# Optimization experiments

Measured on AMD Instinct MI355X. Metric: run time of the kernel, lower is better.

Reference implementation:

```python
"""Hybrid interleaved decoder trunk: 4 residual layers alternating two causal token mixers.

Layer i uses mixer (i mod 2): even layers use gated linear attention (GLA, chunked form,
low-rank data-dependent per-channel decay); odd layers use MoBA block-sparse softmax attention
(blocks of 256 keys, per-query top-3 fully-past blocks by q . mean(k) plus its own causal block,
QK-RMSNorm and full-head-dim rotary). Every mixer is followed by a dense squared-ReLU MLP.
Every sub-layer is pre-RMSNorm'd and adaLN-modulated (shift, scale, gate) from a per-sequence
conditioning vector c.

Inputs:  x (BATCH, SEQ, D_MODEL) f32, c (BATCH, D_MODEL) f32, positions (BATCH, SEQ) int32,
         plus per-layer parameters.
Output:  (BATCH, SEQ, D_MODEL)
"""
import jax, jax.numpy as jnp
from jax import lax
import numpy as np

D_MODEL = 1024
BATCH = 1
SEQ = 16384
DEPTH = 4

N_MIXERS = 2
EPS = 1e-6
GLA_HEADS = 4
GLA_DK = D_MODEL // 2 // GLA_HEADS
GLA_DV = D_MODEL // GLA_HEADS
GLA_GATE_RANK = 16
GLA_GATE_NORM = 16.0
GLA_CHUNK = 64
GLA_IN = 2 * GLA_HEADS * GLA_DK + 2 * GLA_HEADS * GLA_DV + GLA_GATE_RANK
MOBA_HEADS = 8
MOBA_HD = D_MODEL // MOBA_HEADS
MOBA_BLOCK = 256
MOBA_TOPK = 3
MOBA_QCHUNK = 64
MOBA_IN = 3 * MOBA_HEADS * MOBA_HD
ROPE_THETA = 10000.0
D_FF = 4 * D_MODEL
N_GLA_LAYERS = (DEPTH + 1) // 2
N_MOBA_LAYERS = DEPTH // 2


def rms_norm(t, g):
    tf = t.astype(jnp.float32)
    y = tf * lax.rsqrt(jnp.mean(tf * tf, axis=-1, keepdims=True) + EPS)
    return (y * g.astype(jnp.float32)).astype(t.dtype)


def rope(t, positions):
    half = t.shape[-1] // 2
    inv_freq = ROPE_THETA ** (-jnp.arange(half, dtype=jnp.float32) / half)
    ang = positions.astype(jnp.float32)[..., None] * inv_freq
    cos = jnp.cos(ang)[:, :, None, :]
    sin = jnp.sin(ang)[:, :, None, :]
    t1, t2 = t[..., :half], t[..., half:]
    return jnp.concatenate([t1 * cos - t2 * sin, t2 * cos + t1 * sin], axis=-1)


def gla_mixer(h, w_in, w_gate_up, b_gate, onorm_g, w_out):
    """Chunked gated linear attention: S_t = diag(a_t) S_{t-1} + k_t v_t^T, o_t = q_t S_t."""
    B, S, _ = h.shape
    H, DK, DV, L = GLA_HEADS, GLA_DK, GLA_DV, GLA_CHUNK
    NC = S // L
    f32 = jnp.float32
    splits = np.cumsum([H * DK, H * DK, H * DV, H * DV]).tolist()
    q, k, v, r, glr = jnp.split(h @ w_in, splits, axis=-1)
    g = jax.nn.log_sigmoid((glr @ w_gate_up + b_gate).astype(f32)) / GLA_GATE_NORM
    q = q.astype(f32).reshape(B, NC, L, H, DK) * (DK ** -0.5)
    k = k.astype(f32).reshape(B, NC, L, H, DK)
    v = v.astype(f32).reshape(B, NC, L, H, DV)
    G = jnp.cumsum(g.reshape(B, NC, L, H, DK), axis=2)
    G_last = G[:, :, -1]
    q_dec = q * jnp.exp(G)
    k_inv = k * jnp.exp(-G)
    causal = jnp.tril(jnp.ones((L, L), dtype=bool))
    A = jnp.where(causal, jnp.einsum('bnihd,bnjhd->bnhij', q_dec, k_inv), 0.0)
    o_intra = jnp.einsum('bnhij,bnjhv->bnihv', A, v)
    k_tail = k * jnp.exp(G_last[:, :, None] - G)
    U = jnp.einsum('bnjhd,bnjhv->bnhdv', k_tail, v)
    decay = jnp.exp(G_last)

    def step(state, inp):
        a, u = inp
        return a[..., None] * state + u, state

    _, states = lax.scan(step, jnp.zeros((B, H, DK, DV), f32),
                         (jnp.moveaxis(decay, 1, 0), jnp.moveaxis(U, 1, 0)))
    states = jnp.moveaxis(states, 0, 1)
    o_inter = jnp.einsum('bnihd,bnhdv->bnihv', q_dec, states)
    o = (o_intra + o_inter).reshape(B, S, H, DV)
    o = rms_norm(o, onorm_g).reshape(B, S, H * DV) * jax.nn.silu(r.astype(f32))
    return o.astype(h.dtype) @ w_out


def moba_mixer(h, positions, w_in, q_norm_g, k_norm_g, w_out):
    """MoBA: each query attends to its own block (causal) plus top-k fully-past blocks."""
    B, S, _ = h.shape
    H, HD, BS, C = MOBA_HEADS, MOBA_HD, MOBA_BLOCK, MOBA_QCHUNK
    f32 = jnp.float32
    q, k, v = jnp.split(h @ w_in, 3, axis=-1)
    q = rope(rms_norm(q.reshape(B, S, H, HD).astype(f32), q_norm_g), positions)
    k = rope(rms_norm(k.reshape(B, S, H, HD).astype(f32), k_norm_g), positions)
    v = v.reshape(B, S, H, HD).astype(f32)
    NB = -(-S // BS)
    Sp = NB * BS
    pad = ((0, 0), (0, Sp - S), (0, 0), (0, 0))
    q, k, v = jnp.pad(q, pad), jnp.pad(k, pad), jnp.pad(v, pad)
    k_blocks = k.reshape(B, NB, BS, H, HD).transpose(0, 3, 1, 2, 4)
    v_blocks = v.reshape(B, NB, BS, H, HD).transpose(0, 3, 1, 2, 4)
    k_mean = jnp.mean(k_blocks, axis=3)
    gate = jnp.einsum('bshd,bhnd->bshn', q, k_mean)
    own_blk = jnp.arange(Sp) // BS
    past = jnp.arange(NB)[None, :] < own_blk[:, None]
    gate = jnp.where(past[None, :, None, :], gate, -jnp.inf)
    topk = min(MOBA_TOPK, NB)
    _, sel = lax.top_k(gate, topk)
    valid = sel < own_blk[None, :, None, None]

    NQ = Sp // C

    def chunkify(t):
        return jnp.moveaxis(t.reshape(B, NQ, C, *t.shape[2:]), 1, 0)

    scale = HD ** -0.5
    b_idx = jnp.arange(B)[:, None, None, None]
    h_idx = jnp.arange(H)[None, None, :, None]
    q_off = jnp.arange(C)
    k_off = jnp.arange(BS)

    def attend(args):
        ci, qc, sc, vc = args
        s0 = ci * C
        start = (s0 // BS) * BS
        k_own = lax.dynamic_slice_in_dim(k, start, BS, axis=1)
        v_own = lax.dynamic_slice_in_dim(v, start, BS, axis=1)
        kg = k_blocks[b_idx, h_idx, sc]
        vg = v_blocks[b_idx, h_idx, sc]
        s_sel = jnp.einsum('bchd,bchjkd->bchjk', qc, kg) * scale
        s_sel = jnp.where(vc[..., None], s_sel, -jnp.inf).reshape(B, C, H, topk * BS)
        s_own = jnp.einsum('bchd,bkhd->bchk', qc, k_own) * scale
        causal = (start + k_off)[None, :] <= (s0 + q_off)[:, None]
        s_own = jnp.where(causal[None, :, None, :], s_own, -jnp.inf)
        p = jax.nn.softmax(jnp.concatenate([s_sel, s_own], axis=-1), axis=-1)
        p_sel = p[..., :topk * BS].reshape(B, C, H, topk, BS)
        p_own = p[..., topk * BS:]
        return (jnp.einsum('bchjk,bchjkd->bchd', p_sel, vg)
                + jnp.einsum('bchk,bkhd->bchd', p_own, v_own))

    out = lax.map(attend, (jnp.arange(NQ), chunkify(q), chunkify(sel), chunkify(valid)))
    out = jnp.moveaxis(out, 0, 1).reshape(B, Sp, H * HD)[:, :S]
    return out.astype(h.dtype) @ w_out


def sq_relu_mlp(h, w1, w2):
    return jnp.square(jax.nn.relu(h @ w1)) @ w2


def setup_inputs(seed: int = 0) -> dict:
    key = jax.random.key(seed)
    ks = jax.random.split(key, 20)
    D = D_MODEL
    nrm = lambda k, shape, fan_in: jax.random.normal(k, shape, jnp.float32) * (fan_in ** -0.5)
    x = jax.random.normal(ks[0], (BATCH, SEQ, D), jnp.float32)
    c = jax.random.normal(ks[1], (BATCH, D), jnp.float32)
    positions = jnp.broadcast_to(jnp.arange(SEQ, dtype=jnp.int32), (BATCH, SEQ))
    return {
        "x": x,
        "c": c,
        "positions": positions,
        "ada_w": nrm(ks[2], (DEPTH, D, 6 * D), D),
        "ada_b": 0.01 * jax.random.normal(ks[3], (DEPTH, 6 * D), jnp.float32),
        "norm_mix_g": 1.0 + 0.05 * jax.random.normal(ks[4], (DEPTH, D), jnp.float32),
        "norm_mlp_g": 1.0 + 0.05 * jax.random.normal(ks[5], (DEPTH, D), jnp.float32),
        "gla_w_in": nrm(ks[6], (N_GLA_LAYERS, D, GLA_IN), D),
        "gla_w_gate_up": nrm(ks[7], (N_GLA_LAYERS, GLA_GATE_RANK, GLA_HEADS * GLA_DK), GLA_GATE_RANK),
        "gla_b_gate": 0.01 * jax.random.normal(ks[8], (N_GLA_LAYERS, GLA_HEADS * GLA_DK), jnp.float32),
        "gla_onorm_g": 1.0 + 0.05 * jax.random.normal(ks[9], (N_GLA_LAYERS, GLA_DV), jnp.float32),
        "gla_w_out": nrm(ks[10], (N_GLA_LAYERS, GLA_HEADS * GLA_DV, D), GLA_HEADS * GLA_DV),
        "moba_w_in": nrm(ks[11], (N_MOBA_LAYERS, D, MOBA_IN), D),
        "moba_q_norm_g": 1.0 + 0.05 * jax.random.normal(ks[12], (N_MOBA_LAYERS, MOBA_HD), jnp.float32),
        "moba_k_norm_g": 1.0 + 0.05 * jax.random.normal(ks[13], (N_MOBA_LAYERS, MOBA_HD), jnp.float32),
        "moba_w_out": nrm(ks[14], (N_MOBA_LAYERS, MOBA_HEADS * MOBA_HD, D), MOBA_HEADS * MOBA_HD),
        "mlp_w1": nrm(ks[15], (DEPTH, D, D_FF), D),
        "mlp_w2": nrm(ks[16], (DEPTH, D_FF, D), D_FF),
    }


def reference(x, c, positions, ada_w, ada_b, norm_mix_g, norm_mlp_g,
              gla_w_in, gla_w_gate_up, gla_b_gate, gla_onorm_g, gla_w_out,
              moba_w_in, moba_q_norm_g, moba_k_norm_g, moba_w_out,
              mlp_w1, mlp_w2):
    c_act = jax.nn.silu(c)
    for i in range(DEPTH):
        mod = (c_act @ ada_w[i] + ada_b[i])[:, None, :]
        sh1, sc1, g1, sh2, sc2, g2 = jnp.split(mod, 6, axis=-1)
        h = rms_norm(x, norm_mix_g[i]) * (1 + sc1) + sh1
        j = i // N_MIXERS
        if i % N_MIXERS == 0:
            y = gla_mixer(h, gla_w_in[j], gla_w_gate_up[j], gla_b_gate[j],
                          gla_onorm_g[j], gla_w_out[j])
        else:
            y = moba_mixer(h, positions, moba_w_in[j], moba_q_norm_g[j],
                           moba_k_norm_g[j], moba_w_out[j])
        x = x + g1 * y
        h = rms_norm(x, norm_mlp_g[i]) * (1 + sc2) + sh2
        x = x + g2 * sq_relu_mlp(h, mlp_w1[i], mlp_w2[i])
    return x
```

## Files before the change

kernel.hip:

```cpp
#include <hip/hip_runtime.h>
#include <hip/hip_cooperative_groups.h>
#include <cstdio>
#include <cstdint>
#include <cmath>
namespace cg = cooperative_groups;
constexpr int D = 1024, S = 16384, DEPTH = 4, DFF = 4096;
constexpr int GLA_IN = 3088, MB_IN = 3072;
constexpr float EPS = 1e-6f;
#ifndef PROBE
#define PROBE 0
#endif
#ifndef TCAT
#define TCAT 0
#endif
#ifndef TBLK
#define TBLK 0
#endif
#define LAS __attribute__((address_space(3)))
#define GAS __attribute__((address_space(1)))
typedef unsigned short bf16_t;
typedef short bf16x8 __attribute__((ext_vector_type(8)));
typedef short s16x4 __attribute__((ext_vector_type(4)));
typedef float f32x4 __attribute__((ext_vector_type(4)));
typedef float f32x16 __attribute__((ext_vector_type(16)));
// ... 316 lines not shown
__device__ __forceinline__ void xcd_barrier(const XcdBarrier& b) {
    asm volatile("s_waitcnt vmcnt(0)" ::: "memory");
    __syncthreads();
    if (threadIdx.x == 0) {
        unsigned* bar = b.bar; asm volatile("" : "+s"(bar));
        __builtin_amdgcn_s_waitcnt(0);
        unsigned nloc = b.st[0], nx = b.st[1];
        if (nloc == 0u) { xcd_barrier_complete(bar, b.x, nloc, nx); b.st[0] = nloc; b.st[1] = nx; }
        const unsigned old = xb_add(&bar[XB_XSUB(b.x)], 1u);
        const unsigned gen = old / nloc;
        if (old + 1u == (gen + 1u) * nloc) {
            __builtin_amdgcn_fence(__ATOMIC_RELEASE, "agent");
            asm volatile("s_waitcnt vmcnt(0)" ::: "memory");
            const unsigned og = xb_add(&bar[XB_TOP], 1u);
            const unsigned tg = og / nx;
            if (og + 1u == (tg + 1u) * nx) xb_add(&bar[XB_TOPGEN], 1u);
            else XB_SPIN(xb_ld(&bar[XB_TOPGEN]) == tg, bar);
            __builtin_amdgcn_fence(__ATOMIC_ACQUIRE, "agent");
            xb_add(&bar[XB_XGEN(b.x)], 1u);
            asm volatile("s_waitcnt vmcnt(0)" ::: "memory");
        } else {
            XB_SPIN(xb_ld(&bar[XB_XGEN(b.x)]) == gen, bar);
            __builtin_amdgcn_fence(__ATOMIC_ACQUIRE, "agent");
            asm volatile("s_waitcnt vmcnt(0)" ::: "memory");
        }
    }
    __syncthreads();
}
constexpr int NWAVES = 8, NTHR = 512;
constexpr int LDS_BYTES = 147456;
constexpr int RING_BYTES = 131072;
constexpr int MISC_OFF = LDS_BYTES - 256;
constexpr size_t MiB = 1u << 20;
constexpr size_t WS_CTL = 0, CTL_ZERO_BYTES = 1 * MiB;
constexpr size_t WS_MOD = 1 * MiB;
constexpr size_t WS_COS = 2 * MiB, WS_SIN = 6 * MiB;
constexpr size_t WS_WGIN = 10 * MiB;
constexpr size_t WS_WGLR = 22 * MiB;
constexpr size_t WS_WGOUT = 23 * MiB;
constexpr size_t WS_WMIN = 27 * MiB;
constexpr size_t WS_WMOUT = 39 * MiB;
constexpr size_t WS_W1 = 43 * MiB;
constexpr size_t WS_W2 = 75 * MiB;
constexpr size_t WS_H = 107 * MiB;
constexpr size_t WS_MIX = 139 * MiB;
constexpr size_t WS_QKV = 171 * MiB;
constexpr size_t WS_AUX = 267 * MiB;
constexpr size_t WS_HID = 171 * MiB;
constexpr size_t WS_END = 363 * MiB;
constexpr size_t WS_SBUF = WS_AUX;
constexpr size_t WS_GLR = WS_AUX + 32 * MiB;
constexpr size_t WS_DG = WS_AUX + 33 * MiB;
constexpr size_t WS_XB = WS_AUX + 64 * MiB;
constexpr size_t WS_KMEAN = WS_H;
constexpr size_t WS_LPART = WS_H + 1 * MiB;
constexpr size_t WS_LIST = WS_H + 4 * MiB;
constexpr int CW_BAR = 4096;
constexpr int CW_MCNT = 16384;
constexpr int CW_TMO = 0;
constexpr int CW_SEAM = 32768, SEAM_BANK = 64 * 64;
constexpr size_t WS_XBUF = WS_MOD + 512 * 1024;
struct Frame {
    LAS unsigned char* lds;
    int tid, lane, wave, vcu, G;
};
__device__ __forceinline__ Frame opaque(const Frame& F0) { Frame F = F0; int t = F0.tid; asm volatile("" : "+v"(t)); F.tid = t; F.lane = t & 63; F.wave = __builtin_amdgcn_readfirstlane(t >> 6); return F; }
__device__ __forceinline__ float wave_sum(float v) {
#pragma unroll
    for (int o = 1; o < 64; o <<= 1) v += __shfl_xor(v, o);
    return v;
}
__device__ __forceinline__ float silu_f(float x) { return x / (1.f + __expf(-x)); }
__device__ __forceinline__ void sincos_acc(double ang, float& s, float& c) {
    const double n = rint(ang * 0.15915494309189535);
    double r = fma(-n, 6.283185307179586, ang); r = fma(-n, 2.4492935982947064e-16, r);
    const double x = r * 0.25, x2 = x * x;
    const double sn = x * (1.0 + x2 * (-1.0 / 6 + x2 * (1.0 / 120 + x2 * (-1.0 / 5040 + x2 * (1.0 / 362880 + x2 * (-1.0 / 39916800 + x2 * (1.0 / 6227020800.0)))))));
    const double cs = 1.0 + x2 * (-0.5 + x2 * (1.0 / 24 + x2 * (-1.0 / 720 + x2 * (1.0 / 40320 + x2 * (-1.0 / 3628800 + x2 * (1.0 / 479001600 + x2 * (-1.0 / 87178291200.0)))))));
    const double s2 = 2 * sn * cs, c2 = 1 - 2 * sn * sn;
    s = (float)(2 * s2 * c2); c = (float)(1 - 2 * s2 * s2);
}
constexpr int TR_SCR = 64 * 65 * 4;
struct TrItem { const float* W; int ld, n_off, n_cnt, K; bf16_t* WT; int item; };
__device__ __forceinline__ void tr_load(const TrItem& t, int lane, f32x4 (&v)[16]) {
    const int nblk = (t.n_cnt + 63) >> 6, kb = t.item / nblk, nb = t.item - kb * nblk, k0 = 64 * kb, n0 = 64 * nb;
    const int c4 = (lane & 15) * 4, kr = lane >> 4;
    const bool ok = (n0 + c4) < t.n_cnt;
#pragma unroll
    for (int i = 0; i < 16; ++i) v[i] = ok ? *(const f32x4*)(t.W + (size_t)(k0 + 4 * i + kr) * t.ld + t.n_off + n0 + c4) : (f32x4){0.f, 0.f, 0.f, 0.f};
}
__device__ __forceinline__ void tr_store(const TrItem& t, int lane, const f32x4 (&v)[16], LAS float* scr) {
    const int nblk = (t.n_cnt + 63) >> 6, kb = t.item / nblk, nb = t.item - kb * nblk, k0 = 64 * kb, n0 = 64 * nb;
    const int c4 = (lane & 15) * 4, kr = lane >> 4;
#pragma unroll
    for (int i = 0; i < 16; ++i) { LAS float* s = scr + (4 * i + kr) * 65 + c4; s[0] = v[i].x; s[1] = v[i].y; s[2] = v[i].z; s[3] = v[i].w; }
    asm volatile("s_waitcnt lgkmcnt(0)" ::: "memory");
    const int c = lane & 7;
#pragma unroll
    for (int j = 0; j < 8; ++j) { const int n = (lane >> 3) + 8 * j; const LAS float* s = scr + (8 * c) * 65 + n;
        u32x4 o; o.x = cvtpk(s[0 * 65], s[1 * 65]); o.y = cvtpk(s[2 * 65], s[3 * 65]); o.z = cvtpk(s[4 * 65], s[5 * 65]); o.w = cvtpk(s[6 * 65], s[7 * 65]);
        if (n0 + n < t.n_cnt) *(u32x4*)(t.WT + (size_t)(n0 + n) * t.K + k0 + 8 * c) = o; }
    asm volatile("s_waitcnt lgkmcnt(0)" ::: "memory");
}
struct MegaArgs {
    const float* in[18]; float* out; unsigned char* ws; int ph_lo, ph_hi;
};
__device__ __forceinline__ void p0_prologue(const Frame& F0, const MegaArgs& a) {
// ... 335 lines not shown
#pragma unroll
                for (int ks = 0; ks < 4; ++ks) {
                    const s16x4 vlo = vtr(vimg + tr_addr(F.lane, w & 3, 16 * ks + 8 * h)), vhi = vtr(vimg + tr_addr(F.lane, w & 3, 16 * ks + 8 * h + 4));
                    const bf16x8 va = __builtin_shufflevector(vlo, vhi, 0, 1, 2, 3, 4, 5, 6, 7);
#pragma unroll
                    for (int ib = 0; ib < 2; ++ib) {
                        if (ib == 0 && ks >= 2) continue;
                        const int irow = 32 * ib + l31;
                        const bf16x8 pb = *(const LAS bf16x8*)(lds + GL_P + irow * GL_PST + 16 * (2 * ks + h));
                        oT[ib] = MFMA32(va, pb, oT[ib]);
                    }
                }
            }
            float ssq[2];
#pragma unroll
            for (int ib = 0; ib < 2; ++ib) { float s = 0.f;
#pragma unroll
                for (int r = 0; r < 16; ++r) s += oT[ib][r] * oT[ib][r];
                s += __shfl_xor(s, 32); ssq[ib] = s; }
            if (h == 0) { ((LAS float*)(lds + GL_RED))[w * 64 + l31] = ssq[0]; ((LAS float*)(lds + GL_RED))[w * 64 + 32 + l31] = ssq[1]; }
            __syncthreads();
#pragma unroll
            for (int ib = 0; ib < 2; ++ib) {
                float tot = 0.f;
#pragma unroll
                for (int ww = 0; ww < 8; ++ww) tot += ((LAS float*)(lds + GL_RED))[ww * 64 + 32 * ib + l31];
                const float rn = 1.0f / sqrtf(tot * (1.f / 256.f) + EPS);
                const int t = t0 + 32 * ib + l31;
#pragma unroll
                for (int g = 0; g < 4; ++g) {
                    const int e0 = 32 * w + 8 * g + 4 * h;
                    const u32x2 rg = *(const u32x2*)(QKV + (size_t)t * 3072 + 2048 + hd * 256 + e0);
                    const f32x4 ogv = *(const f32x4*)(og + e0);
                    const float r0 = bflo(rg.x), r1 = bfhi(rg.x), r2 = bflo(rg.y), r3 = bfhi(rg.y);
                    const float y0 = oT[ib][4 * g + 0] * rn * ogv.x * (r0 / (1.f + __expf(-r0)));
                    const float y1 = oT[ib][4 * g + 1] * rn * ogv.y * (r1 / (1.f + __expf(-r1)));
                    const float y2 = oT[ib][4 * g + 2] * rn * ogv.z * (r2 / (1.f + __expf(-r2)));
                    const float y3 = oT[ib][4 * g + 3] * rn * ogv.w * (r3 / (1.f + __expf(-r3)));
                    u32x2 o; o.x = cvtpk(y0, y1); o.y = cvtpk(y2, y3);
                    *(u32x2*)(MIX + (size_t)t * D + hd * 256 + e0) = o;
                }
            }
            if (c < 3) gla_state_update(F, St);
            __syncthreads();
        }
    }
}
constexpr int MB_LIST_H = 516096;
__device__ __forceinline__ int mb_list_off(int n) { return 256 * (63 * n - (n * (n - 1)) / 2); }
constexpr int MB_OST = 2 * 128 * 256, MB_OSTW = 32 * 264;
constexpr int MB_PRE = MB_OST + 8 * MB_OSTW, MB_END = MB_PRE + 2064;
static_assert(MB_END <= MISC_OFF, "moba lds");

__device__ __forceinline__ void moba_m1(const Frame& F0, bf16_t* __restrict__ QKV, const float* __restrict__ COS, const float* __restrict__ SIN,
                                        const float* __restrict__ qg, const float* __restrict__ kg, float* __restrict__ KMEAN) {
    const Frame F = opaque(F0);
    LAS unsigned char* lds = F.lds;
    const int hh = F.lane >> 3, j = F.lane & 7;
    for (int u = F.vcu; u < 512; u += F.G) {
        const int which = (u >= 256), n = (u & 255) >> 2, part = u & 3;
        const int tbase = n * 256 + part * 64, cnt = 64;
        const float* g = which ? kg : qg;
        const float gsc = which ? 1.0f : (0.08838834764831845f * 1.4426950408889634f);
        float g1[8], g2[8], a1[8], a2[8];
#pragma unroll
        for (int e = 0; e < 8; ++e) { g1[e] = g[8 * j + e] * gsc; g2[e] = g[64 + 8 * j + e] * gsc; a1[e] = 0.f; a2[e] = 0.f; }
#pragma unroll 4
        for (int it = F.wave; it < cnt; it += NWAVES) {
            const int t = tbase + it;
            bf16_t* p = QKV + (size_t)t * 3072 + which * 1024 + hh * 128 + 8 * j;
            const u32x4 ra = *(const u32x4*)p, rb = *(const u32x4*)(p + 64);
            const f32x4 c0 = *(const f32x4*)(COS + (size_t)t * 64 + 8 * j), c1 = *(const f32x4*)(COS + (size_t)t * 64 + 8 * j + 4);
            const f32x4 s0 = *(const f32x4*)(SIN + (size_t)t * 64 + 8 * j), s1 = *(const f32x4*)(SIN + (size_t)t * 64 + 8 * j + 4);
            float x1[8] = {bflo(ra.x), bfhi(ra.x), bflo(ra.y), bfhi(ra.y), bflo(ra.z), bfhi(ra.z), bflo(ra.w), bfhi(ra.w)};
            float x2[8] = {bflo(rb.x), bfhi(rb.x), bflo(rb.y), bfhi(rb.y), bflo(rb.z), bfhi(rb.z), bflo(rb.w), bfhi(rb.w)};
            const float cs[8] = {c0.x, c0.y, c0.z, c0.w, c1.x, c1.y, c1.z, c1.w};
            const float sn[8] = {s0.x, s0.y, s0.z, s0.w, s1.x, s1.y, s1.z, s1.w};
            float ss = 0.f;
#pragma unroll
            for (int e = 0; e < 8; ++e) ss += x1[e] * x1[e] + x2[e] * x2[e];
            ss += __shfl_xor(ss, 1); ss += __shfl_xor(ss, 2); ss += __shfl_xor(ss, 4);
            const float r = 1.0f / sqrtf(ss * (1.f / 128.f) + EPS);
            float o1[8], o2[8];
#pragma unroll
            for (int e = 0; e < 8; ++e) { const float y1 = x1[e] * r * g1[e], y2 = x2[e] * r * g2[e]; o1[e] = y1 * cs[e] - y2 * sn[e]; o2[e] = y2 * cs[e] + y1 * sn[e]; a1[e] += o1[e]; a2[e] += o2[e]; }
            u32x4 wa, wb;
            wa.x = cvtpk(o1[0], o1[1]); wa.y = cvtpk(o1[2], o1[3]); wa.z = cvtpk(o1[4], o1[5]); wa.w = cvtpk(o1[6], o1[7]);
            wb.x = cvtpk(o2[0], o2[1]); wb.y = cvtpk(o2[2], o2[3]); wb.z = cvtpk(o2[4], o2[5]); wb.w = cvtpk(o2[6], o2[7]);
            *(u32x4*)p = wa; *(u32x4*)(p + 64) = wb;
        }
        if (which) {
            LAS float* red = (LAS float*)lds;
#pragma unroll
            for (int e = 0; e < 8; ++e) { red[(F.wave * 64 + F.lane) * 16 + e] = a1[e]; red[(F.wave * 64 + F.lane) * 16 + 8 + e] = a2[e]; }
            __syncthreads();
#pragma unroll
            for (int k = 0; k < 2; ++k) {
                const int o = F.tid * 2 + k, head = o >> 7, d = o & 127;
                const int ln = head * 8 + ((d & 63) >> 3), slot = (d >> 6) * 8 + (d & 7);
                float s = 0.f;
#pragma unroll
                for (int w = 0; w < 8; ++w) s += red[(w * 64 + ln) * 16 + slot];
                KMEAN[(((size_t)part * 8 + head) * 64 + n) * 128 + d] = s * (1.f / 256.f);
            }
            __syncthreads();
        }
    }
}
#define MB_INS(v, i) do { const float v_ = (v); const int i_ = (i); \
    const bool b0_ = v_ > v0 || (v_ == v0 && i_ < i0), b1_ = v_ > v1 || (v_ == v1 && i_ < i1), b2_ = v_ > v2 || (v_ == v2 && i_ < i2); \
    if (b0_) { v2 = v1; i2 = i1; v1 = v0; i1 = i0; v0 = v_; i0 = i_; } else if (b1_) { v2 = v1; i2 = i1; v1 = v_; i1 = i_; } else if (b2_) { v2 = v_; i2 = i_; } } while (0)
__device__ __forceinline__ void moba_m2(const Frame& F0, const bf16_t* __restrict__ QKV, const float* __restrict__ KMEAN, unsigned* __restrict__ gcnt, int* __restrict__ LIST) {
    const Frame F = opaque(F0);
    LAS unsigned char* lds = F.lds;
    LAS int* cntl = (LAS int*)lds;
    LAS float* kml = (LAS float*)(lds + 1024);
    const int h2 = F.lane >> 5, l31 = F.lane & 31, w = F.wave;
    for (int u = F.vcu; u < 512; u += F.G) {
        const int b = u >> 3, h = u & 7;
        if (b == 0) continue;
        if (F.tid < 64) cntl[F.tid] = 0;
#pragma unroll
        for (int k = 0; k < 4; ++k) { const int idx = F.tid + 512 * k, nr = idx >> 5, c4 = (idx & 31) * 4;
            if (nr < b) { const float* src = KMEAN + ((size_t)h * 64 + nr) * 128 + c4;
                const f32x4 v = (*(const f32x4*)src + *(const f32x4*)(src + 8 * 64 * 128)) + (*(const f32x4*)(src + 2 * 8 * 64 * 128) + *(const f32x4*)(src + 3 * 8 * 64 * 128));
                *(LAS f32x4*)(kml + nr * 132 + c4) = v; } }
        __syncthreads();
        const int t = b * 256 + 32 * w + l31;
        bf16x8 qf[8];
#pragma unroll
        for (int s = 0; s < 8; ++s) qf[s] = *(const bf16x8*)(QKV + (size_t)t * 3072 + h * 128 + 16 * s + 8 * h2);
        float v0 = -INFINITY, v1 = -INFINITY, v2 = -INFINITY; int i0 = 64, i1 = 64, i2 = 64;
#pragma unroll
        for (int nb = 0; nb < 2; ++nb) {
            if (nb == 1 && b <= 32) continue;
            f32x16 acc;
#pragma unroll
            for (int r = 0; r < 16; ++r) acc[r] = 0.f;
            const LAS float* kmp = kml + (32 * nb + l31) * 132 + 8 * h2;
#pragma unroll
            for (int s = 0; s < 8; ++s) {
                const f32x4 ka = *(const LAS f32x4*)(kmp + 16 * s), kb = *(const LAS f32x4*)(kmp + 16 * s + 4);
                u32x4 hi; hi.x = cvtpk(ka.x, ka.y); hi.y = cvtpk(ka.z, ka.w); hi.z = cvtpk(kb.x, kb.y); hi.w = cvtpk(kb.z, kb.w);
                u32x4 lo; lo.x = cvtpk(ka.x - bflo(hi.x), ka.y - bfhi(hi.x)); lo.y = cvtpk(ka.z - bflo(hi.y), ka.w - bfhi(hi.y));
                lo.z = cvtpk(kb.x - bflo(hi.z), kb.y - bfhi(hi.z)); lo.w = cvtpk(kb.z - bflo(hi.w), kb.w - bfhi(hi.w));
                acc = MFMA32(__builtin_bit_cast(bf16x8, hi), qf[s], acc);
                acc = MFMA32(__builtin_bit_cast(bf16x8, lo), qf[s], acc);
            }
#pragma unroll
            for (int r = 0; r < 16; ++r) { const int n = 32 * nb + crow(r, h2); const float gv = (n < b) ? acc[r] : -INFINITY; MB_INS(gv, n); }
        }
        { const float p0 = __shfl_xor(v0, 32), p1 = __shfl_xor(v1, 32), p2 = __shfl_xor(v2, 32); const int q0 = __shfl_xor(i0, 32), q1 = __shfl_xor(i1, 32), q2 = __shfl_xor(i2, 32);
          MB_INS(p0, q0); MB_INS(p1, q1); MB_INS(p2, q2); }
        int pos0 = 0, pos1 = 0, pos2 = 0;
        const bool e0 = (h2 == 0) && (v0 > -INFINITY), e1 = (h2 == 0) && (v1 > -INFINITY), e2 = (h2 == 0) && (v2 > -INFINITY);
        if (e0) pos0 = __hip_atomic_fetch_add(cntl + i0, 1, __ATOMIC_RELAXED, __HIP_MEMORY_SCOPE_WORKGROUP);
        if (e1) pos1 = __hip_atomic_fetch_add(cntl + i1, 1, __ATOMIC_RELAXED, __HIP_MEMORY_SCOPE_WORKGROUP);
        if (e2) pos2 = __hip_atomic_fetch_add(cntl + i2, 1, __ATOMIC_RELAXED, __HIP_MEMORY_SCOPE_WORKGROUP);
        __syncthreads();
        if (F.tid < 64) { const int c = cntl[F.tid]; int base = 0; if (c > 0) base = (int)__hip_atomic_fetch_add(gcnt + h * 64 + F.tid, (unsigned)c, __ATOMIC_RELAXED, __HIP_MEMORY_SCOPE_AGENT); cntl[64 + F.tid] = base; }
        __syncthreads();
        int* lst = LIST + (size_t)h * MB_LIST_H;
        if (e0) lst[mb_list_off(i0) + cntl[64 + i0] + pos0] = (t << 2) | 0;
        if (e1) lst[mb_list_off(i1) + cntl[64 + i1] + pos1] = (t << 2) | 1;
        if (e2) lst[mb_list_off(i2) + cntl[64 + i2] + pos2] = (t << 2) | 2;
        __syncthreads();
    }
}
constexpr int MB_HALF = 128 * 256;
__device__ __forceinline__ unsigned off_x(unsigned row, unsigned ch) { return 256u * row + 16u * (ch ^ (((row & 3) << 2) | ((row >> 2) & 3))); }
__device__ __forceinline__ void mb_decode(int v, const LAS int* pre, const unsigned* __restrict__ gcnt, int& h, int& n, int& count, int& lbase, bool& own) {
    if (v < 512) { n = v >> 3; h = v & 7; count = 256; lbase = 0; own = true; return; }
    const int x = v - 512; int lo_ = 0, hi_ = 511;
    while (lo_ < hi_) { const int mid = (lo_ + hi_) >> 1; if (pre[mid] > x) hi_ = mid; else lo_ = mid + 1; }
    const int hn = lo_; h = hn >> 6; n = hn & 63;
    const int tile = x - (hn ? pre[hn - 1] : 0);
    count = (int)gcnt[hn] - tile * 256; if (count > 256) count = 256;
    lbase = h * MB_LIST_H + mb_list_off(n) + tile * 256; own = false;
}
// ... 253 lines not shown
    for (int i = 0; i < nk; ++i) {
        const bf16_t* vp = qkv + (size_t)skey[i] * 3072 + 2048 + h * 128;
        const float p = sp[i];
        o0 += p * bf2f(vp[lane]); o1 += p * bf2f(vp[lane + 64]);
    }
    const float inv = 1.f / sum;
    out[(size_t)t * D + h * 128 + lane] = (bf16_t)(cvtpk(o0 * inv, 0.f) & 0xffffu);
    out[(size_t)t * D + h * 128 + lane + 64] = (bf16_t)(cvtpk(o1 * inv, 0.f) & 0xffffu);
}
constexpr int PH_PER_LAYER = 10, PH_L0 = 2, N_PHASES = PH_L0 + DEPTH * PH_PER_LAYER;
__global__ void __launch_bounds__(NTHR, 2) mega(MegaArgs args) {
    extern __shared__ __attribute__((aligned(16))) unsigned char lds_raw[];
    Frame F;
    F.lds = (LAS unsigned char*)lds_raw;
    F.tid = threadIdx.x; F.lane = F.tid & 63; F.wave = __builtin_amdgcn_readfirstlane(F.tid >> 6);
    F.G = gridDim.x; { const int bx = blockIdx.x; F.vcu = (F.G % 8 == 0) ? (bx % 8) * (F.G / 8) + bx / 8 : bx; }
    volatile LAS unsigned* MISC = (volatile LAS unsigned*)(F.lds + MISC_OFF);
    unsigned char* ws = args.ws;
    unsigned* ctl = (unsigned*)(ws + WS_CTL);
    for (int u = F.tid; u < (LDS_BYTES - MISC_OFF) / 4; u += NTHR) ((LAS unsigned*)(F.lds + MISC_OFF))[u] = 0u;
    __syncthreads();
    XcdBarrier bar = xcd_barrier_post(ctl + CW_BAR, MISC + 8);
    const int lo = args.ph_lo, hi = args.ph_hi;
#define IN(k) (lo <= (k) && (k) < hi)
#define SEAM(k) do { if (lo <= (k) && (k) + 1 < hi) xcd_barrier(bar); } while (0)
    const float* mod = (const float*)(ws + WS_MOD);
    bf16_t* H = (bf16_t*)(ws + WS_H); bf16_t* MIX = (bf16_t*)(ws + WS_MIX); bf16_t* QKV = (bf16_t*)(ws + WS_QKV); bf16_t* HID = (bf16_t*)(ws + WS_HID);
    float* xout = args.out;
    bf16_t* XB = (bf16_t*)(ws + WS_XB);

    if (IN(0)) { p0_prologue(F, args); }
    if (lo < 0) cg::this_grid().sync();
    if (lo <= 0 && 1 < hi) xcd_barrier(bar);
    if (IN(1)) { norm_phase(F, args.in[0], args.in[5], mod + D, mod, H); }
    SEAM(1);
#pragma unroll 1
    for (int L = 0; L < DEPTH; ++L) {
        const int pb = PH_L0 + L * PH_PER_LAYER, j = L >> 1;
        const float* m = mod + (size_t)L * 6 * D;
        if (pb + PH_PER_LAYER <= lo || pb >= hi) continue;
        if ((L & 1) == 0) {
            if (IN(pb + 0)) {
                pg8::Gemm g{H, (const bf16_t*)(ws + WS_WGIN) + (size_t)j * 3072 * D, S, 3072, D}; pg8::StaticOrder So; So.init(S, 3072, F.G, (int)blockIdx.x);
                pg8::EpiBf16<0> E{QKV, 3072};
                pg8::gemm_phase<pg8::EpiBf16<0>, pg8::StaticOrder, true, true>(F.lds, g, So, E);
                glr_phase(F, H, (const bf16_t*)(ws + WS_WGLR) + (size_t)j * 16 * D, (float*)(ws + WS_GLR));
            }
            SEAM(pb + 0);
        } else {
            if (IN(pb + 0)) {
                pg8::Gemm g{H, (const bf16_t*)(ws + WS_WMIN) + (size_t)j * 3072 * D, S, 3072, D}; pg8::StaticOrder So; So.init(S, 3072, F.G, (int)blockIdx.x);
                pg8::EpiBf16<0> E{QKV, 3072};
                pg8::gemm_phase<pg8::EpiBf16<0>, pg8::StaticOrder, true, true>(F.lds, g, So, E);
            }
            SEAM(pb + 0);
        }
        if ((L & 1) == 0) {
            unsigned char* ws = args.ws; asm volatile("" : "+s"(ws));
            const float* wupg = args.in[8] + (size_t)j * 16 * 512; const float* bgg = args.in[9] + (size_t)j * 512;
            if (IN(pb + 1)) gla_g1(F, QKV, (const float*)(ws + WS_GLR), wupg, bgg, (float*)(ws + WS_SBUF), (float*)(ws + WS_DG));
            SEAM(pb + 1);
            if (IN(pb + 2)) gla_g2(F, (float*)(ws + WS_SBUF), (const float*)(ws + WS_DG));
            SEAM(pb + 2);
            if (IN(pb + 3)) gla_g3(F, QKV, (const float*)(ws + WS_GLR), wupg, bgg, (const float*)(ws + WS_SBUF), args.in[10] + (size_t)j * 256, MIX);
            if (lo <= pb + 3 && pb + 5 < hi) xcd_barrier(bar);
        } else {
            unsigned char* ws = args.ws; asm volatile("" : "+s"(ws));
            unsigned* gcnt = (unsigned*)(ws + WS_CTL) + CW_MCNT + j * 512;
            if (IN(pb + 1)) moba_m1(F, QKV, (const float*)(ws + WS_COS), (const float*)(ws + WS_SIN), args.in[13] + (size_t)j * 128, args.in[14] + (size_t)j * 128, (float*)(ws + WS_KMEAN));
            SEAM(pb + 1);
            if (IN(pb + 2)) moba_m2(F, QKV, (const float*)(ws + WS_KMEAN), gcnt, (int*)(ws + WS_LIST));
            SEAM(pb + 2);
            if (IN(pb + 3)) moba_m3(F, QKV, gcnt, (const int*)(ws + WS_LIST), (bf16_t*)xout, (bf16_t*)(ws + WS_AUX), MIX, (float*)(ws + WS_LPART));
            SEAM(pb + 3);
            if (IN(pb + 4)) moba_m4(F, (const bf16_t*)xout, (const bf16_t*)(ws + WS_AUX), (const float*)(ws + WS_LPART), MIX);
            SEAM(pb + 4);
        }
        if (IN(pb + 5)) {
            const bf16_t* wo = ((L & 1) == 0) ? (const bf16_t*)(ws + WS_WGOUT) + (size_t)j * D * D : (const bf16_t*)(ws + WS_WMOUT) + (size_t)j * D * D;
            pg8::Gemm g{MIX, wo, S, D, D}; pg8::StaticOrder So; So.init(S, D, F.G, (int)blockIdx.x);
            if (L == 0) {
                pg8::EpiResidNorm<true> E{args.in[0], XB, D, m + 2 * D, args.in[6] + (size_t)L * D, m + 4 * D, m + 3 * D, H, (float*)(ws + WS_XBUF), ctl + CW_SEAM + (2 * L) * SEAM_BANK, ctl + CW_TMO, EPS};
                pg8::gemm_phase<pg8::EpiResidNorm<true>, pg8::StaticOrder, false, true>(F.lds, g, So, E);
            } else {
                pg8::EpiResidNorm<false> E{XB, XB, D, m + 2 * D, args.in[6] + (size_t)L * D, m + 4 * D, m + 3 * D, H, (float*)(ws + WS_XBUF), ctl + CW_SEAM + (2 * L) * SEAM_BANK, ctl + CW_TMO, EPS};
                pg8::gemm_phase<pg8::EpiResidNorm<false>, pg8::StaticOrder, false, true>(F.lds, g, So, E);
            }
        }
        SEAM(pb + 5);
        if (IN(pb + 7)) {
            pg8::Gemm g{H, (const bf16_t*)(ws + WS_W1) + (size_t)L * DFF * D, S, DFF, D}; pg8::StaticOrder So; So.init(S, DFF, F.G, (int)blockIdx.x);
            pg8::EpiBf16<1> E{HID, DFF};
            pg8::gemm_phase<pg8::EpiBf16<1>, pg8::StaticOrder, true, true>(F.lds, g, So, E);
        }
        SEAM(pb + 7);
        if (IN(pb + 8)) {
            pg8::Gemm g{HID, (const bf16_t*)(ws + WS_W2) + (size_t)L * D * DFF, S, D, DFF}; pg8::StaticOrder So; So.init(S, D, F.G, (int)blockIdx.x);
            pg8::EpiResid E{XB, xout, D, m + 5 * D};
            if (L + 1 < DEPTH) {
                const float* mn = mod + (size_t)(L + 1) * 6 * D;
                pg8::EpiResidNorm<false> EN{XB, XB, D, m + 5 * D, args.in[5] + (size_t)(L + 1) * D, mn + D, mn, H, (float*)(ws + WS_XBUF), ctl + CW_SEAM + (2 * L + 1) * SEAM_BANK, ctl + CW_TMO, EPS};
                pg8::gemm_phase<pg8::EpiResidNorm<false>, pg8::StaticOrder, false, true>(F.lds, g, So, EN);
            } else
            pg8::gemm_phase<pg8::EpiResid, pg8::StaticOrder, false, true>(F.lds, g, So, E);
        }
        if (L + 1 < DEPTH) SEAM(pb + 8);
    }
#undef IN
#undef SEAM
}
static int g_grid = 0;
static void launch_mega(MegaArgs a, int lo, int hi, hipStream_t stream) {
    a.ph_lo = lo; a.ph_hi = hi;
    (void)hipMemsetAsync((char*)a.ws + WS_CTL + CW_BAR * 4, 0, XCD_BAR_WORDS * 4, stream);
    void* params[] = {&a};
    hipError_t e = hipLaunchCooperativeKernel((const void*)mega, dim3(g_grid), dim3(NTHR), params, LDS_BYTES, stream);
    if (e != hipSuccess) fprintf(stderr, "cooperative launch failed: %s (grid %d)\n", hipGetErrorString(e), g_grid);
}
extern "C" void kernel_launch(void* const* d_in, const int* in_sizes, int n_in, void* d_out, int out_size, void* d_ws, size_t ws_size, hipStream_t stream) {
    if (g_grid == 0) {
        int dev = 0, cus = 0, per_cu = 0;
        (void)hipGetDevice(&dev);
        (void)hipDeviceGetAttribute(&cus, hipDeviceAttributeMultiprocessorCount, dev);
// ... 14 lines not shown
```

Baseline: 2.528 ms.

## Fuse MoBA QK-norm/rope/key-mean pass into QKV GEMM tail per tile

The separate MoBA m1 phase and its grid-wide seam are removed. After the QKV projection GEMM, each block reprocesses the q/k output tiles it just produced (up to 3 units in static order), applying RMSNorm, rotary and the per-block key mean while the data may still be cache-resident. Because each key block is now covered by a single 256-token tile, KMEAN is written as one partial instead of four, and m2 reads it directly. This saves one grid barrier and some global traffic. The risks are assuming the static GEMM order maps tiles to blocks so the loop covers every tile, and adding work to the GEMM phase tail.

```diff
diff --git a/kernel.hip b/kernel.hip
--- a/kernel.hip
+++ b/kernel.hip
@@ -392,7 +392,7 @@
 constexpr size_t WS_GLR = WS_AUX + 32 * MiB;
 constexpr size_t WS_DG = WS_AUX + 33 * MiB;
 constexpr size_t WS_XB = WS_AUX + 64 * MiB;
-constexpr size_t WS_KMEAN = WS_H;
+constexpr size_t WS_KMEAN = WS_MOD + 128 * 1024;
 constexpr size_t WS_LPART = WS_H + 1 * MiB;
 constexpr size_t WS_LIST = WS_H + 4 * MiB;
 constexpr int CW_BAR = 4096;
@@ -834,59 +834,63 @@
 constexpr int MB_PRE = MB_OST + 8 * MB_OSTW, MB_END = MB_PRE + 2064;
 static_assert(MB_END <= MISC_OFF, "moba lds");
 
-__device__ __forceinline__ void moba_m1(const Frame& F0, bf16_t* __restrict__ QKV, const float* __restrict__ COS, const float* __restrict__ SIN,
-                                        const float* __restrict__ qg, const float* __restrict__ kg, float* __restrict__ KMEAN) {
+__device__ __forceinline__ void moba_m1_tile(const Frame& F, int pm, int pn, bf16_t* __restrict__ QKV, const float* __restrict__ COS, const float* __restrict__ SIN,
+                                             const float* __restrict__ qg, const float* __restrict__ kg, float* __restrict__ KMEAN) {
+    LAS unsigned char* lds = F.lds;
+    const int which = (pn >= 4), h0 = 2 * (pn & 3);
+    const int ts = F.lane >> 4, hs = (F.lane >> 3) & 1, j = F.lane & 7;
+    const float* g = which ? kg : qg;
+    const float gsc = which ? 1.0f : (0.08838834764831845f * 1.4426950408889634f);
+    float g1[8], g2[8], a1[8], a2[8];
+#pragma unroll
+    for (int e = 0; e < 8; ++e) { g1[e] = g[8 * j + e] * gsc; g2[e] = g[64 + 8 * j + e] * gsc; a1[e] = 0.f; a2[e] = 0.f; }
+#pragma unroll 2
+    for (int it = 0; it < 8; ++it) {
+        const int t = pm * 256 + (it * 8 + F.wave) * 4 + ts;
+        bf16_t* p = QKV + (size_t)t * 3072 + which * 1024 + (h0 + hs) * 128 + 8 * j;
+        const u32x4 ra = *(const u32x4*)p, rb = *(const u32x4*)(p + 64);
+        const f32x4 c0 = *(const f32x4*)(COS + (size_t)t * 64 + 8 * j), c1 = *(const f32x4*)(COS + (size_t)t * 64 + 8 * j + 4);
+        const f32x4 s0 = *(const f32x4*)(SIN + (size_t)t * 64 + 8 * j), s1 = *(const f32x4*)(SIN + (size_t)t * 64 + 8 * j + 4);
+        float x1[8] = {bflo(ra.x), bfhi(ra.x), bflo(ra.y), bfhi(ra.y), bflo(ra.z), bfhi(ra.z), bflo(ra.w), bfhi(ra.w)};
+        float x2[8] = {bflo(rb.x), bfhi(rb.x), bflo(rb.y), bfhi(rb.y), bflo(rb.z), bfhi(rb.z), bflo(rb.w), bfhi(rb.w)};
+        const float cs[8] = {c0.x, c0.y, c0.z, c0.w, c1.x, c1.y, c1.z, c1.w};
+        const float sn[8] = {s0.x, s0.y, s0.z, s0.w, s1.x, s1.y, s1.z, s1.w};
+        float ss = 0.f;
+#pragma unroll
+        for (int e = 0; e < 8; ++e) ss += x1[e] * x1[e] + x2[e] * x2[e];
+        ss += __shfl_xor(ss, 1); ss += __shfl_xor(ss, 2); ss += __shfl_xor(ss, 4);
+        const float r = 1.0f / sqrtf(ss * (1.f / 128.f) + EPS);
+        float o1[8], o2[8];
+#pragma unroll
+        for (int e = 0; e < 8; ++e) { const float y1 = x1[e] * r * g1[e], y2 = x2[e] * r * g2[e]; o1[e] = y1 * cs[e] - y2 * sn[e]; o2[e] = y2 * cs[e] + y1 * sn[e]; a1[e] += o1[e]; a2[e] += o2[e]; }
+        u32x4 wa, wb;
+        wa.x = cvtpk(o1[0], o1[1]); wa.y = cvtpk(o1[2], o1[3]); wa.z = cvtpk(o1[4], o1[5]); wa.w = cvtpk(o1[6], o1[7]);
+        wb.x = cvtpk(o2[0], o2[1]); wb.y = cvtpk(o2[2], o2[3]); wb.z = cvtpk(o2[4], o2[5]); wb.w = cvtpk(o2[6], o2[7]);
+        *(u32x4*)p = wa; *(u32x4*)(p + 64) = wb;
+    }
+    if (which) {
+#pragma unroll
+        for (int e = 0; e < 8; ++e) { a1[e] += __shfl_xor(a1[e], 16); a1[e] += __shfl_xor(a1[e], 32); a2[e] += __shfl_xor(a2[e], 16); a2[e] += __shfl_xor(a2[e], 32); }
+        LAS float* red = (LAS float*)lds;
+        if (ts == 0) {
+#pragma unroll
+            for (int e = 0; e < 8; ++e) { red[(F.wave * 2 + hs) * 128 + 8 * j + e] = a1[e]; red[(F.wave * 2 + hs) * 128 + 64 + 8 * j + e] = a2[e]; } }
+        __syncthreads();
+        if (F.tid < 256) { const int hh = F.tid >> 7, d = F.tid & 127; float s = 0.f;
+#pragma unroll
+            for (int w = 0; w < 8; ++w) s += red[(w * 2 + hh) * 128 + d];
+            KMEAN[((size_t)(h0 + hh) * 64 + pm) * 128 + d] = s * (1.f / 256.f); }
+        __syncthreads();
+    }
+}
+__device__ __forceinline__ void moba_m1_tail(const Frame& F0, int G, int c, bf16_t* __restrict__ QKV, const float* __restrict__ COS, const float* __restrict__ SIN,
+                                             const float* __restrict__ qg, const float* __restrict__ kg, float* __restrict__ KMEAN) {
     const Frame F = opaque(F0);
-    LAS unsigned char* lds = F.lds;
-    const int hh = F.lane >> 3, j = F.lane & 7;
-    for (int u = F.vcu; u < 512; u += F.G) {
-        const int which = (u >= 256), n = (u & 255) >> 2, part = u & 3;
-        const int tbase = n * 256 + part * 64, cnt = 64;
-        const float* g = which ? kg : qg;
-        const float gsc = which ? 1.0f : (0.08838834764831845f * 1.4426950408889634f);
-        float g1[8], g2[8], a1[8], a2[8];
-#pragma unroll
-        for (int e = 0; e < 8; ++e) { g1[e] = g[8 * j + e] * gsc; g2[e] = g[64 + 8 * j + e] * gsc; a1[e] = 0.f; a2[e] = 0.f; }
-#pragma unroll 4
-        for (int it = F.wave; it < cnt; it += NWAVES) {
-            const int t = tbase + it;
-            bf16_t* p = QKV + (size_t)t * 3072 + which * 1024 + hh * 128 + 8 * j;
-            const u32x4 ra = *(const u32x4*)p, rb = *(const u32x4*)(p + 64);
-            const f32x4 c0 = *(const f32x4*)(COS + (size_t)t * 64 + 8 * j), c1 = *(const f32x4*)(COS + (size_t)t * 64 + 8 * j + 4);
-            const f32x4 s0 = *(const f32x4*)(SIN + (size_t)t * 64 + 8 * j), s1 = *(const f32x4*)(SIN + (size_t)t * 64 + 8 * j + 4);
-            float x1[8] = {bflo(ra.x), bfhi(ra.x), bflo(ra.y), bfhi(ra.y), bflo(ra.z), bfhi(ra.z), bflo(ra.w), bfhi(ra.w)};
-            float x2[8] = {bflo(rb.x), bfhi(rb.x), bflo(rb.y), bfhi(rb.y), bflo(rb.z), bfhi(rb.z), bflo(rb.w), bfhi(rb.w)};
-            const float cs[8] = {c0.x, c0.y, c0.z, c0.w, c1.x, c1.y, c1.z, c1.w};
-            const float sn[8] = {s0.x, s0.y, s0.z, s0.w, s1.x, s1.y, s1.z, s1.w};
-            float ss = 0.f;
-#pragma unroll
-            for (int e = 0; e < 8; ++e) ss += x1[e] * x1[e] + x2[e] * x2[e];
-            ss += __shfl_xor(ss, 1); ss += __shfl_xor(ss, 2); ss += __shfl_xor(ss, 4);
-            const float r = 1.0f / sqrtf(ss * (1.f / 128.f) + EPS);
-            float o1[8], o2[8];
-#pragma unroll
-            for (int e = 0; e < 8; ++e) { const float y1 = x1[e] * r * g1[e], y2 = x2[e] * r * g2[e]; o1[e] = y1 * cs[e] - y2 * sn[e]; o2[e] = y2 * cs[e] + y1 * sn[e]; a1[e] += o1[e]; a2[e] += o2[e]; }
-            u32x4 wa, wb;
-            wa.x = cvtpk(o1[0], o1[1]); wa.y = cvtpk(o1[2], o1[3]); wa.z = cvtpk(o1[4], o1[5]); wa.w = cvtpk(o1[6], o1[7]);
-            wb.x = cvtpk(o2[0], o2[1]); wb.y = cvtpk(o2[2], o2[3]); wb.z = cvtpk(o2[4], o2[5]); wb.w = cvtpk(o2[6], o2[7]);
-            *(u32x4*)p = wa; *(u32x4*)(p + 64) = wb;
-        }
-        if (which) {
-            LAS float* red = (LAS float*)lds;
-#pragma unroll
-            for (int e = 0; e < 8; ++e) { red[(F.wave * 64 + F.lane) * 16 + e] = a1[e]; red[(F.wave * 64 + F.lane) * 16 + 8 + e] = a2[e]; }
-            __syncthreads();
-#pragma unroll
-            for (int k = 0; k < 2; ++k) {
-                const int o = F.tid * 2 + k, head = o >> 7, d = o & 127;
-                const int ln = head * 8 + ((d & 63) >> 3), slot = (d >> 6) * 8 + (d & 7);
-                float s = 0.f;
-#pragma unroll
-                for (int w = 0; w < 8; ++w) s += red[(w * 64 + ln) * 16 + slot];
-                KMEAN[(((size_t)part * 8 + head) * 64 + n) * 128 + d] = s * (1.f / 256.f);
-            }
-            __syncthreads();
-        }
+    pg8::StaticOrder So; So.init(S, 3072, G, c);
+#pragma unroll 1
+    for (int i = 0; i < 3; ++i) {
+        pg8::Unit u; if (!So.next(i, u)) break;
+        if (u.pn < 8) moba_m1_tile(F, u.pm, u.pn, QKV, COS, SIN, qg, kg, KMEAN);
     }
 }
 #define MB_INS(v, i) do { const float v_ = (v); const int i_ = (i); \
@@ -904,9 +908,7 @@
         if (F.tid < 64) cntl[F.tid] = 0;
 #pragma unroll
         for (int k = 0; k < 4; ++k) { const int idx = F.tid + 512 * k, nr = idx >> 5, c4 = (idx & 31) * 4;
-            if (nr < b) { const float* src = KMEAN + ((size_t)h * 64 + nr) * 128 + c4;
-                const f32x4 v = (*(const f32x4*)src + *(const f32x4*)(src + 8 * 64 * 128)) + (*(const f32x4*)(src + 2 * 8 * 64 * 128) + *(const f32x4*)(src + 3 * 8 * 64 * 128));
-                *(LAS f32x4*)(kml + nr * 132 + c4) = v; } }
+            if (nr < b) { const f32x4 v = *(const f32x4*)(KMEAN + ((size_t)h * 64 + nr) * 128 + c4); *(LAS f32x4*)(kml + nr * 132 + c4) = v; } }
         __syncthreads();
         const int t = b * 256 + 32 * w + l31;
         bf16x8 qf[8];
@@ -1266,6 +1268,8 @@
                 pg8::Gemm g{H, (const bf16_t*)(ws + WS_WMIN) + (size_t)j * 3072 * D, S, 3072, D}; pg8::StaticOrder So; So.init(S, 3072, F.G, (int)blockIdx.x);
                 pg8::EpiBf16<0> E{QKV, 3072};
                 pg8::gemm_phase<pg8::EpiBf16<0>, pg8::StaticOrder, true, true>(F.lds, g, So, E);
+                asm volatile("s_waitcnt vmcnt(0)" ::: "memory"); __syncthreads();
+                moba_m1_tail(F, F.G, (int)blockIdx.x, QKV, (const float*)(args.ws + WS_COS), (const float*)(args.ws + WS_SIN), args.in[13] + (size_t)j * 128, args.in[14] + (size_t)j * 128, (float*)(args.ws + WS_KMEAN));
             }
             SEAM(pb + 0);
         }
@@ -1281,8 +1285,6 @@
         } else {
             unsigned char* ws = args.ws; asm volatile("" : "+s"(ws));
             unsigned* gcnt = (unsigned*)(ws + WS_CTL) + CW_MCNT + j * 512;
-            if (IN(pb + 1)) moba_m1(F, QKV, (const float*)(ws + WS_COS), (const float*)(ws + WS_SIN), args.in[13] + (size_t)j * 128, args.in[14] + (size_t)j * 128, (float*)(ws + WS_KMEAN));
-            SEAM(pb + 1);
             if (IN(pb + 2)) moba_m2(F, QKV, (const float*)(ws + WS_KMEAN), gcnt, (int*)(ws + WS_LIST));
             SEAM(pb + 2);
             if (IN(pb + 3)) moba_m3(F, QKV, gcnt, (const int*)(ws + WS_LIST), (bf16_t*)xout, (bf16_t*)(ws + WS_AUX), MIX, (float*)(ws + WS_LPART));
```

New measurement: 2.506 ms. No clear change (-0.9%).
